# Kernel optimization log

Measured on AMD Instinct MI355X. Metric: run time of the kernel, lower is better.

Reference implementation:

```python
"""Two-layer bidirectional hybrid encoder trunk with parallel head groups (Hymba-style).

Each layer: x -> RMSNorm -> ONE combined input projection whose columns are split between
  * an MLA head group (DeepSeek-V3 multi-head latent attention: low-rank q latent, low-rank
    compressed kv latent, decoupled shared rotary key), dense bidirectional softmax attention
    swept over 128-query blocks, and
  * a GLA head group (gated linear attention with low-rank data-dependent decay, chunked form),
    run once forward and once backward with separate decay parameters, directions summed,
    per-head RMSNorm,
each branch multiplied by its own SiLU gate path (Mamba-block widening), concatenated over head
groups, ONE output projection, residual add; then a Gemma-3n-style per-layer input embedding
p[i] is projected to D_MODEL, gated by sigmoid(W * RMSNorm(residual)) and added. Final RMSNorm.

Inputs: x (BATCH, SEQ, D_MODEL) f32, p (DEPTH, BATCH, SEQ, PLE_DIM) f32,
positions (BATCH, SEQ) int32, per-layer weights stacked on a leading DEPTH axis.
Output: (BATCH, SEQ, D_MODEL).
"""
import jax, jax.numpy as jnp
from jax import lax

D_MODEL = 1024
BATCH = 8
SEQ = 4096
DEPTH = 2

PLE_DIM = 256
EPS = 1e-6

MLA_HEADS = 4
MLA_Q_RANK = 384
MLA_KV_RANK = 256
MLA_NOPE = 128
MLA_ROPE = 64
MLA_V = 128
MLA_WIDTH = MLA_HEADS * MLA_V
ROPE_THETA = 10000.0
Q_BLOCK = 128

GLA_HEADS = 4
GLA_DK = 64
GLA_DV = 128
GLA_WIDTH = GLA_HEADS * GLA_DV
GLA_GATE_RANK = 16
GLA_TAU = 16.0
GLA_CHUNK = 64

D_MIX = MLA_WIDTH + GLA_WIDTH

IN_SPLITS = (
    MLA_Q_RANK,
    MLA_KV_RANK,
    MLA_ROPE,
    MLA_WIDTH,
    GLA_HEADS * GLA_DK,
    GLA_HEADS * GLA_DK,
    GLA_WIDTH,
    GLA_GATE_RANK,
    GLA_GATE_RANK,
    GLA_WIDTH,
)
D_IN = sum(IN_SPLITS)


def rmsnorm(x, g):
    xf = x.astype(jnp.float32)
    y = xf * lax.rsqrt(jnp.mean(xf * xf, axis=-1, keepdims=True) + EPS)
    return (y * g.astype(jnp.float32)).astype(x.dtype)


def split_cols(u, sizes):
    out, start = [], 0
    for s in sizes:
        out.append(u[..., start:start + s])
        start += s
    return out


def apply_rope(x, pos):
    half = MLA_ROPE // 2
    inv = ROPE_THETA ** (-jnp.arange(half, dtype=jnp.float32) / half)
    ang = pos.astype(jnp.float32)[..., None] * inv
    cos, sin = jnp.cos(ang), jnp.sin(ang)
    if x.ndim == 4:
        cos, sin = cos[:, :, None, :], sin[:, :, None, :]
    xf = x.astype(jnp.float32)
    x1, x2 = xf[..., :half], xf[..., half:]
    return jnp.concatenate([x1 * cos - x2 * sin, x1 * sin + x2 * cos], axis=-1).astype(x.dtype)


def mla_branch(c_q, c_kv, k_rope, pos, q_norm, w_uq, kv_norm, w_ukv):
    B, S, _ = c_q.shape
    q = (rmsnorm(c_q, q_norm) @ w_uq).reshape(B, S, MLA_HEADS, MLA_NOPE + MLA_ROPE)
    q_nope = q[..., :MLA_NOPE]
    q_rope = apply_rope(q[..., MLA_NOPE:], pos)
    kv = (rmsnorm(c_kv, kv_norm) @ w_ukv).reshape(B, S, MLA_HEADS, MLA_NOPE + MLA_V)
    k_nope, v = kv[..., :MLA_NOPE], kv[..., MLA_NOPE:]
    k_r = apply_rope(k_rope, pos)
    scale = (MLA_NOPE + MLA_ROPE) ** -0.5
    nb = S // Q_BLOCK
    qn_b = q_nope.reshape(B, nb, Q_BLOCK, MLA_HEADS, MLA_NOPE).transpose(1, 0, 2, 3, 4)
    qr_b = q_rope.reshape(B, nb, Q_BLOCK, MLA_HEADS, MLA_ROPE).transpose(1, 0, 2, 3, 4)

    def block(args):
        qn, qr = args
        s = (jnp.einsum('bqhd,bkhd->bhqk', qn, k_nope)
             + jnp.einsum('bqhr,bkr->bhqk', qr, k_r))
        prob = jax.nn.softmax(s.astype(jnp.float32) * scale, axis=-1).astype(v.dtype)
        return jnp.einsum('bhqk,bkhd->bqhd', prob, v)

    o = lax.map(block, (qn_b, qr_b))
    return o.transpose(1, 0, 2, 3, 4).reshape(B, S, MLA_WIDTH)


def gla_chunked(q, k, v, log_a):
    """Causal (in scan direction) gated linear attention, chunked form.
    q,k,log_a: (B,S,H,DK); v: (B,S,H,DV) -> (B,S,H,DV).
    o_t = sum_{s<=t} (q_t * prod_{r=s+1..t} a_r) . k_s  v_s
    """
    B, S, H, DK = q.shape
    DV = v.shape[-1]
    C = GLA_CHUNK
    N = S // C

    def to_chunks(t):
        return t.astype(jnp.float32).reshape(B, N, C, H, -1).transpose(1, 0, 3, 2, 4)

    qc, kc, vc, gc = to_chunks(q), to_chunks(k), to_chunks(v), to_chunks(log_a)
    b = jnp.cumsum(gc, axis=-2)
    ref = b[..., C // 2 - 1:C // 2, :]
    q_in = qc * jnp.exp(b - ref)
    k_in = kc * jnp.exp(ref - b)
    mask = jnp.tril(jnp.ones((C, C), dtype=bool))
    A = jnp.where(mask, jnp.einsum('nbhid,nbhjd->nbhij', q_in, k_in), 0.0)
    o_intra = jnp.einsum('nbhij,nbhjv->nbhiv', A, vc)

    b_last = b[..., -1:, :]
    q_inter = qc * jnp.exp(b)
    k_state = kc * jnp.exp(b_last - b)
    decay = jnp.exp(b_last[..., 0, :])

    def step(state, inp):
        qi, ki, vi, di = inp
        o = jnp.einsum('bhid,bhdv->bhiv', qi, state)
        state = state * di[..., None] + jnp.einsum('bhjd,bhjv->bhdv', ki, vi)
        return state, o

    s0 = jnp.zeros((B, H, DK, DV), jnp.float32)
    _, o_inter = lax.scan(step, s0, (q_inter, k_state, vc, decay))
    o = o_intra + o_inter
    return o.transpose(1, 0, 3, 2, 4).reshape(B, S, H, DV).astype(v.dtype)


def gla_branch(q, k, v, lr_f, lr_b, w_g_f, b_g_f, w_g_b, b_g_b, out_norm):
    B, S, _ = q.shape
    q = (q * GLA_DK ** -0.5).reshape(B, S, GLA_HEADS, GLA_DK)
    k = k.reshape(B, S, GLA_HEADS, GLA_DK)
    v = v.reshape(B, S, GLA_HEADS, GLA_DV)
    la_f = (jax.nn.log_sigmoid((lr_f @ w_g_f + b_g_f).astype(jnp.float32)) / GLA_TAU)
    la_b = (jax.nn.log_sigmoid((lr_b @ w_g_b + b_g_b).astype(jnp.float32)) / GLA_TAU)
    la_f = la_f.reshape(B, S, GLA_HEADS, GLA_DK)
    la_b = la_b.reshape(B, S, GLA_HEADS, GLA_DK)
    o_f = gla_chunked(q, k, v, la_f)
    flip = lambda t: jnp.flip(t, axis=1)
    o_b = flip(gla_chunked(flip(q), flip(k), flip(v), flip(la_b)))
    o = rmsnorm(o_f + o_b, out_norm)
    return o.reshape(B, S, GLA_WIDTH)


def setup_inputs(seed: int = 0) -> dict:
    key = jax.random.key(seed)
    ks = jax.random.split(key, 24)
    nrm = lambda k, shape, fan_in: jax.random.normal(k, shape, jnp.float32) * fan_in ** -0.5
    gain = lambda k, shape: 1.0 + 0.02 * jax.random.normal(k, shape, jnp.float32)
    L = DEPTH
    x = jax.random.normal(ks[0], (BATCH, SEQ, D_MODEL), jnp.float32)
    p = jax.random.normal(ks[1], (DEPTH, BATCH, SEQ, PLE_DIM), jnp.float32)
    offs = jax.random.randint(ks[2], (BATCH, 1), 0, 1024, dtype=jnp.int32)
    positions = offs + jnp.arange(SEQ, dtype=jnp.int32)[None, :]
    return {
        "x": x,
        "p": p,
        "positions": positions,
        "ln_mix": gain(ks[3], (L, D_MODEL)),
        "w_in": nrm(ks[4], (L, D_MODEL, D_IN), D_MODEL),
        "mla_q_norm": gain(ks[5], (L, MLA_Q_RANK)),
        "w_uq": nrm(ks[6], (L, MLA_Q_RANK, MLA_HEADS * (MLA_NOPE + MLA_ROPE)), MLA_Q_RANK),
        "mla_kv_norm": gain(ks[7], (L, MLA_KV_RANK)),
        "w_ukv": nrm(ks[8], (L, MLA_KV_RANK, MLA_HEADS * (MLA_NOPE + MLA_V)), MLA_KV_RANK),
        "gla_w_gate_fwd": nrm(ks[9], (L, GLA_GATE_RANK, GLA_HEADS * GLA_DK), GLA_GATE_RANK),
        "gla_b_gate_fwd": 0.1 * jax.random.normal(ks[10], (L, GLA_HEADS * GLA_DK), jnp.float32),
        "gla_w_gate_bwd": nrm(ks[11], (L, GLA_GATE_RANK, GLA_HEADS * GLA_DK), GLA_GATE_RANK),
        "gla_b_gate_bwd": 0.1 * jax.random.normal(ks[12], (L, GLA_HEADS * GLA_DK), jnp.float32),
        "gla_out_norm": gain(ks[13], (L, GLA_DV)),
        "w_out": nrm(ks[14], (L, D_MIX, D_MODEL), D_MIX),
        "ple_norm": gain(ks[15], (L, D_MODEL)),
        "w_ple_gate": nrm(ks[16], (L, D_MODEL, D_MODEL), D_MODEL),
        "w_ple_proj": nrm(ks[17], (L, PLE_DIM, D_MODEL), PLE_DIM),
        "final_norm": gain(ks[18], (D_MODEL,)),
    }


def reference(x, p, positions, ln_mix, w_in, mla_q_norm, w_uq, mla_kv_norm, w_ukv,
              gla_w_gate_fwd, gla_b_gate_fwd, gla_w_gate_bwd, gla_b_gate_bwd,
              gla_out_norm, w_out, ple_norm, w_ple_gate, w_ple_proj, final_norm):
    h = x
    for i in range(DEPTH):
        u = rmsnorm(h, ln_mix[i]) @ w_in[i]
        (c_q, c_kv, k_rope, gate_a, gq, gk, gv, lr_f, lr_b, gate_g) = split_cols(u, IN_SPLITS)
        y_mla = mla_branch(c_q, c_kv, k_rope, positions,
                           mla_q_norm[i], w_uq[i], mla_kv_norm[i], w_ukv[i]) * jax.nn.silu(gate_a)
        y_gla = gla_branch(gq, gk, gv, lr_f, lr_b,
                           gla_w_gate_fwd[i], gla_b_gate_fwd[i],
                           gla_w_gate_bwd[i], gla_b_gate_bwd[i],
                           gla_out_norm[i]) * jax.nn.silu(gate_g)
        h = h + jnp.concatenate([y_mla, y_gla], axis=-1) @ w_out[i]
        gate = jax.nn.sigmoid(rmsnorm(h, ple_norm[i]) @ w_ple_gate[i])
        h = h + gate * (p[i] @ w_ple_proj[i])
    return rmsnorm(h, final_norm)
```

## Files before the change

### kernel.hip

```cpp
#include <hip/hip_runtime.h>
#include <hip/hip_cooperative_groups.h>
#include <cstdio>
#include <cstdint>
namespace cg = cooperative_groups;

__device__ __forceinline__ int tid_now(int wid_s) { int l; asm volatile("v_mbcnt_lo_u32_b32 %0, -1, 0\n\tv_mbcnt_hi_u32_b32 %0, -1, %0" : "=v"(l)); return (wid_s << 6) | l; }
__device__ __forceinline__ float shx(float v, int lane, int mask) { return __builtin_bit_cast(float, __builtin_amdgcn_ds_bpermute((lane ^ mask) << 2, __builtin_bit_cast(int, v))); }
namespace pg8 {
#define PG8_LAS __attribute__((address_space(3)))
typedef unsigned short bf16_t;
typedef short bf16x8 __attribute__((ext_vector_type(8)));
typedef float f32x4 __attribute__((ext_vector_type(4)));
typedef unsigned u32x4 __attribute__((ext_vector_type(4)));
constexpr int BM = 256, BK = 64, HALF = 128, HTB = HALF * BK * 2  , STAGE_BYTES = 8 * HTB, NXCD = 8, WGM = 8;

__host__ __device__ __forceinline__ int lds_byte(int r, int c) { const int st = (r >> 4) * 2 + (c >> 5), rr = r & 15, cc = c & 31, ob = rr * 64 + cc * 2; return st * 1024 + (ob ^ (((ob >> 9) & 1) << 5)); }
__host__ __device__ __forceinline__ void stage_rc(int b, int& R, int& C) { const int st = b / 1024, sb = b % 1024, swz = sb ^ (((sb >> 9) & 1) << 5); R = (st >> 1) * 16 + swz / 64; C = (st & 1) * 32 + (swz % 64) / 2; }
__host__ __device__ __forceinline__ int perm32(int rho) { const int n = rho >> 4, i = rho & 15; return 8 * (i >> 2) + 4 * n + (i & 3); }

struct Unit { int pm, pn; };
struct Gemm { const bf16_t* A; const bf16_t* Bt; int M, N, K; };

struct StaticOrder {
    int nM, nN, nwg, G, c;
// ... 175 lines not shown
    }
    if (n < 512) { const int h = n >> 7, j = n & 127; return h * 256 + j; }
    { const int m = n - 512, h = m >> 7, j = m & 127; return h * 256 + 128 + j; }
}
__device__ __forceinline__ void conv_w(const float* __restrict__ src, int K, int Nsrc, bf16_t* __restrict__ dst, int Ndst, const float* __restrict__ gain, int mode, int gtid, int gsz) {
    const int total = Ndst * (K / 8);
    for (int idx = gtid; idx < total; idx += gsz) {
        const int n = idx % Ndst, k0 = (idx / Ndst) * 8; float sc; const int s = wmap(mode, n, sc);
        float v[8];
#pragma unroll
        for (int j = 0; j < 8; ++j) v[j] = (s >= 0) ? src[(size_t)(k0 + j) * Nsrc + s] * (gain ? gain[k0 + j] : 1.f) * sc : 0.f;
        u32x4 w; w.x = cvt_pk_bf16(v[0], v[1]); w.y = cvt_pk_bf16(v[2], v[3]); w.z = cvt_pk_bf16(v[4], v[5]); w.w = cvt_pk_bf16(v[6], v[7]);
        *(u32x4*)(dst + (size_t)n * K + k0) = w;
    }
}
__device__ __forceinline__ void conv_w_tiled(const float* __restrict__ src, int K, int Nsrc, bf16_t* __restrict__ dst, int Ndst, const float* __restrict__ gain, int mode, float* tile, int tid, int first, int stride) {
    const int ntn = Ndst >> 6, nt = ntn * (K >> 6);
    const int nn = tid & 63, kq = tid >> 6, nn2 = tid >> 3, kseg = tid & 7;
    for (int t = first; t < nt; t += stride) {
        const int n0 = (t % ntn) * 64, k0 = (t / ntn) * 64;
        float sc; const int sidx = wmap(mode, n0 + nn, sc);
        float v[8];
#pragma unroll
        for (int i = 0; i < 8; ++i) v[i] = (sidx >= 0) ? src[(size_t)(k0 + kq + 8 * i) * Nsrc + sidx] * sc : 0.f;
#pragma unroll
        for (int i = 0; i < 8; ++i) tile[(kq + 8 * i) * 65 + nn] = v[i];
        __syncthreads();
        float o[8];
#pragma unroll
        for (int j = 0; j < 8; ++j) o[j] = tile[(kseg * 8 + j) * 65 + nn2] * (gain ? gain[k0 + kseg * 8 + j] : 1.f);
        u32x4 w; w.x = cvt_pk_bf16(o[0], o[1]); w.y = cvt_pk_bf16(o[2], o[3]); w.z = cvt_pk_bf16(o[4], o[5]); w.w = cvt_pk_bf16(o[6], o[7]);
        *(u32x4*)(dst + (size_t)(n0 + nn2) * K + k0 + kseg * 8) = w;
        __syncthreads();
    }
}
__device__ __forceinline__ void conv_layer_weights(const Params& P, int l, float* tile, int tid, int first, int stride) {
    unsigned char* wb = P.ws + WS_W + l * W_LSTRIDE;
    conv_w_tiled(P.w_in + (size_t)l * DM * DIN, 1024, DIN, (bf16_t*)(wb + WO_IN), DINP, P.ln_mix + l * 1024, 1, tile, tid, first, stride);
    conv_w_tiled(P.w_uq + (size_t)l * 384 * 768, 384, 768, (bf16_t*)(wb + WO_UQ), 768, P.q_norm + l * 384, 2, tile, tid, first, stride);
    conv_w_tiled(P.w_ukv + (size_t)l * 256 * 1024, 256, 1024, (bf16_t*)(wb + WO_UKV), 1024, P.kv_norm + l * 256, 3, tile, tid, first, stride);
    conv_w_tiled(P.w_pp + (size_t)l * 256 * 1024, 256, 1024, (bf16_t*)(wb + WO_PP), 1024, nullptr, 0, tile, tid, first, stride);
    conv_w_tiled(P.w_out + (size_t)l * 1024 * 1024, 1024, 1024, (bf16_t*)(wb + WO_OUT), 1024, nullptr, 0, tile, tid, first, stride);
    conv_w_tiled(P.w_pg + (size_t)l * 1024 * 1024, 1024, 1024, (bf16_t*)(wb + WO_PG), 1024, P.ple_norm + l * 1024, 0, tile, tid, first, stride);
}
__device__ __forceinline__ void prologue(const Params& P, int wid_s, float* tile) {
    const int tid = tid_now(wid_s); const int gtid = blockIdx.x * 512 + tid, gsz = gridDim.x * 512;
    unsigned char* ws = P.ws;
    conv_layer_weights(P, 0, tile, tid, blockIdx.x, gridDim.x);
    { f32x2* R = (f32x2*)(ws + WS_ROPE);
      for (int i = gtid; i < T * 32; i += gsz) { const int row = i >> 5, k = i & 31; const float inv = powf(10000.f, -(float)k / 32.f); const float ang = (float)P.pos[row] * inv;
        double rev = (double)ang * 0.15915494309189535; rev -= floor(rev); const float rf = (float)rev;
        f32x2 cs; cs.x = __builtin_amdgcn_cosf(rf); cs.y = __builtin_amdgcn_sinf(rf); R[i] = cs; } }
    { bf16_t* XB = (bf16_t*)(ws + WS_XBA); float* SS = (float*)(ws + WS_SSA); const int lane = tid & 63, gw = gtid >> 6, nw = gsz >> 6;
      for (int row = gw; row < T; row += nw) { float sacc = 0.f; f32x4 va[2], vb[2];
#pragma unroll
        for (int it = 0; it < 2; ++it) { const int col = it * 512 + lane * 8; va[it] = *(const f32x4*)(P.x + (size_t)row * 1024 + col); vb[it] = *(const f32x4*)(P.x + (size_t)row * 1024 + col + 4); }
#pragma unroll
        for (int it = 0; it < 2; ++it) { const int col = it * 512 + lane * 8; sacc += dot4(va[it]) + dot4(vb[it]); *(u32x4*)(XB + (size_t)row * 1024 + col) = pack8(va[it], vb[it]); }
#pragma unroll
        for (int o = 32; o >= 1; o >>= 1) sacc += shx(sacc, lane, o);
        if (lane < 16) SS[(size_t)row * 16 + lane] = (lane == 0) ? sacc : 0.f; } }
}

#define GAS1 __attribute__((address_space(1)))
__device__ __forceinline__ void gst16(void* p, u32x4 v) { *(GAS1 u32x4*)p = v; }
__device__ __forceinline__ void gst16f(void* p, f32x4 v) { *(GAS1 f32x4*)p = v; }
__device__ __forceinline__ void gst4f(void* p, float v) { *(GAS1 float*)p = v; }
__device__ __forceinline__ f32x4 gld16f(const void* p) { return *(const GAS1 f32x4*)p; }
__device__ __forceinline__ u32x4 gld16(const void* p) { return *(const GAS1 u32x4*)p; }
__device__ __forceinline__ void unpack8(u32x4 w, f32x4& a, f32x4& b) {
    a[0] = __builtin_bit_cast(float, w.x << 16); a[1] = __builtin_bit_cast(float, w.x & 0xffff0000u); a[2] = __builtin_bit_cast(float, w.y << 16); a[3] = __builtin_bit_cast(float, w.y & 0xffff0000u);
    b[0] = __builtin_bit_cast(float, w.z << 16); b[1] = __builtin_bit_cast(float, w.z & 0xffff0000u); b[2] = __builtin_bit_cast(float, w.w << 16); b[3] = __builtin_bit_cast(float, w.w & 0xffff0000u);
}
__device__ __forceinline__ void row_rstd(float (&rs)[2][4], const float* __restrict__ Pp, int stride, int off, int np, float invdim, int row0, int fq, int ln_) {
    f32x4 v[2][4];
#pragma unroll
    for (int ai = 0; ai < 2; ++ai)
#pragma unroll
        for (int m = 0; m < 4; ++m) v[ai][m] = (4 * fq < np) ? gld16f(Pp + (size_t)(row0 + ai * 128 + m * 16) * stride + off + 4 * fq) : (f32x4){0.f, 0.f, 0.f, 0.f};
#pragma unroll
    for (int ai = 0; ai < 2; ++ai)
#pragma unroll
        for (int m = 0; m < 4; ++m) { float s = (v[ai][m][0] + v[ai][m][1]) + (v[ai][m][2] + v[ai][m][3]);
            s += shx(s, ln_, 16); s += shx(s, ln_, 32); rs[ai][m] = rsqrtf(s * invdim + EPS); }
}
__device__ __forceinline__ void rope8(f32x4& v0, f32x4& v1, const f32x2* __restrict__ rp) {
    const f32x4 c01 = gld16f(rp), c23 = gld16f(rp + 2);
    f32x4 o0, o1;
    o0[0] = v0[0] * c01[0] - v0[1] * c01[1]; o0[1] = v0[0] * c01[1] + v0[1] * c01[0];
    o0[2] = v0[2] * c01[2] - v0[3] * c01[3]; o0[3] = v0[2] * c01[3] + v0[3] * c01[2];
    o1[0] = v1[0] * c23[0] - v1[1] * c23[1]; o1[1] = v1[0] * c23[1] + v1[1] * c23[0];
    o1[2] = v1[2] * c23[2] - v1[3] * c23[3]; o1[3] = v1[2] * c23[3] + v1[3] * c23[2];
    v0 = o0; v1 = o1;
}
struct Epi1 {
    static constexpr bool PERM = true, AFTER_DRAIN = false;
    unsigned char* wsb;
    __device__ __forceinline__ void operator()(const f32x4 (&acc)[2][2][4][2], const pg8::Unit& u, int wr, int wc, int fr, int fq) const {
        const int ln_ = tid_now(0) & 63; fr = ln_ & 15; fq = ln_ >> 4;
        unsigned char* ws = wsb; asm volatile("" : "+s"(ws));
        const float* SS = (const float*)(ws + WS_SSA); const f32x2* rope = (const f32x2*)(ws + WS_ROPE); float* SSC = (float*)(ws + WS_SSC);
        bf16_t* CQ = (bf16_t*)(ws + WS_CQ); bf16_t* CKV = (bf16_t*)(ws + WS_CKV); bf16_t* K = (bf16_t*)(ws + WS_K); bf16_t* LR = (bf16_t*)(ws + WS_LR); bf16_t* GA = (bf16_t*)(ws + WS_GA);
        bf16_t* GQ = (bf16_t*)(ws + WS_GQ); bf16_t* GK = (bf16_t*)(ws + WS_GK); bf16_t* GV = (bf16_t*)(ws + WS_GV); bf16_t* GG = (bf16_t*)(ws + WS_GG);
        const int row0 = u.pm * 256 + wr * 64 + fr; float rs[2][4]; row_rstd(rs, SS, 16, 0, 16, 1.f / 1024.f, row0, fq, ln_);
        const int hc = wc * 32 + fq * 8;
#pragma unroll
        for (int bj = 0; bj < 2; ++bj) { const int hf = u.pn * 2 + bj;
#pragma unroll
            for (int ai = 0; ai < 2; ++ai)
#pragma unroll
                for (int m = 0; m < 4; ++m) { const size_t row = (size_t)(row0 + ai * 128 + m * 16); const float r = rs[ai][m];
                    f32x4 v0 = acc[ai][bj][m][0] * r, v1 = acc[ai][bj][m][1] * r;
                    if (hf < 5) { float ss = dot4(v0) + dot4(v1); ss += shx(ss, ln_, 16); ss += shx(ss, ln_, 32); const u32x4 w = pack8(v0, v1);
                        if (hf < 3) { gst16(CQ + row * 384 + hf * 128 + hc, w); if (fq == 0) gst4f(SSC + (row * 32 + hf * 4 + wc), ss); }
// ... 206 lines not shown
  pv_one<0>(o[0], vb, pa0, pa1, pa2, pa3); pv_one<1>(o[1], vb, pa0, pa1, pa2, pa3); pv_one<2>(o[2], vb, pa0, pa1, pa2, pa3); pv_one<3>(o[3], vb, pa0, pa1, pa2, pa3);
}
__device__ __forceinline__ void attn_unit(const bf16_t* __restrict__ Qb, const bf16_t* __restrict__ Kh, const bf16_t* __restrict__ Vh,
                                          const bf16_t* __restrict__ Gb, bf16_t* __restrict__ Ob, int seq, char* lds, int wid_s) {
  const int tid = tid_now(wid_s), wid = tid >> 6, lane = tid & 63, r32 = lane & 31, hi = lane >> 5;
  char* V_lds = lds; char* K_lds = lds + 2 * SHM_V;
  float* ws = (float*)(lds + 2 * SHM_V + 2 * SHM_K) + wid * 64; float* li_l = ws; float* al_l = ws + 32;
  float m_reg = -1e30f, l_reg = 0; f32x16 o[4] = {}; bf16x8 qr[12];
  const bf16_t* Qw = Qb + (size_t)(wid * QBLK + r32) * LDQ + hi * 8;
#pragma unroll
  for (int d0 = 0; d0 < 12; ++d0) qr[d0] = *(const bf16x8*)(Qw + d0 * 16);
  const int sr = tid >> 4, sc = (tid & 15) * 8, vst0 = v_st(sr, sc), vst1 = v_st(32 + sr, sc);
  const int kc0 = tid, kc1 = tid + 512, kc2 = tid + 1024;
  const int kr0 = kc0 / 24, kr1 = kc1 / 24, kr2 = kc2 / 24, kq0 = (kc0 % 24) * 8, kq1 = (kc1 % 24) * 8, kq2 = (kc2 % 24) * 8;
  const int kst0 = KSWZ(kr0, kq0 * 2), kst1 = KSWZ(kr1, kq1 * 2), kst2 = KSWZ(kr2, kq2 * 2);
  const int kg0 = kr0 * LDK + kq0, kg1 = kr1 * LDK + kq1, kg2 = kr2 * LDK + kq2;
  const int vb0 = (int)(uintptr_t)V_lds + v_rd_base(lane);
  bf16x8 vs0, vs1, ks0, ks1, ks2;
#define SLOAD(k0) do { vs0 = *(const bf16x8*)(Vh + (size_t)((k0) + sr) * LDV + sc); vs1 = *(const bf16x8*)(Vh + (size_t)((k0) + 32 + sr) * LDV + sc); \
    const bf16_t* kp_ = Kh + (size_t)(k0) * LDK; ks0 = *(const bf16x8*)(kp_ + kg0); ks1 = *(const bf16x8*)(kp_ + kg1); ks2 = *(const bf16x8*)(kp_ + kg2); } while (0)
#define SWRITE(b) do { *(bf16x8*)(V_lds + (b) * SHM_V + vst0) = vs0; *(bf16x8*)(V_lds + (b) * SHM_V + vst1) = vs1; \
    *(bf16x8*)(K_lds + (b) * SHM_K + kst0) = ks0; *(bf16x8*)(K_lds + (b) * SHM_K + kst1) = ks1; *(bf16x8*)(K_lds + (b) * SHM_K + kst2) = ks2; } while (0)
#define SWAIT() asm volatile("s_waitcnt vmcnt(0)" ::: "memory")
#define RESC(a) do { if (__any((a) < 1.f)) { if (hi == 0) al_l[r32] = (a); asm volatile("s_waitcnt lgkmcnt(0)" ::: "memory"); \
    _Pragma("unroll") for (int d = 0; d < 4; ++d) _Pragma("unroll") for (int r = 0; r < 16; ++r) o[d][r] *= al_l[crow(r, hi)]; } } while (0)
  f32x16 pA0, pA1, pB0, pB1; float mnA, mnB, alA, alB; bf16x8 pa0, pa1, pa2, pa3; const int NT = seq / KVBLK;
  SLOAD(0); SWAIT(); SWRITE(0); __syncthreads();
  qkt(pA0, pA1, K_lds, qr, r32, hi); partialSM(pA0, pA1, m_reg, mnA, alA);
  SLOAD(KVBLK); SWAIT(); SWRITE(1); __syncthreads();
  for (int j = 1; j + 1 < NT; j += 2) {
    SBAR(); qkt(pB0, pB1, K_lds + SHM_K, qr, r32, hi);
    finishSM(pA0, pA1, alA, l_reg, pa0, pa1, pa2, pa3); SBAR();
    SLOAD((j + 1) * KVBLK); SBAR();
    pv_d0(o, vb0, pa0, pa1, pa2, pa3); partialSM(pB0, pB1, m_reg, mnB, alB);
    __syncthreads(); SWAIT(); SWRITE(0);
    RESC(alB); __syncthreads();
    SBAR(); qkt(pA0, pA1, K_lds, qr, r32, hi);
    finishSM(pB0, pB1, alB, l_reg, pa0, pa1, pa2, pa3); SBAR();
    SLOAD((j + 2) * KVBLK); SBAR();
    pv_d0(o, vb0 + SHM_V, pa0, pa1, pa2, pa3); partialSM(pA0, pA1, m_reg, mnA, alA);
    __syncthreads(); SWAIT(); SWRITE(1);
    RESC(alA); __syncthreads();
  }
  SBAR(); qkt(pB0, pB1, K_lds + SHM_K, qr, r32, hi);
  finishSM(pA0, pA1, alA, l_reg, pa0, pa1, pa2, pa3); SBAR();
  pv_d0(o, vb0, pa0, pa1, pa2, pa3); partialSM(pB0, pB1, m_reg, mnB, alB);
  __syncthreads(); RESC(alB);
  finishSM(pB0, pB1, alB, l_reg, pa0, pa1, pa2, pa3); SBAR();
  pv_d0(o, vb0 + SHM_V, pa0, pa1, pa2, pa3);
  if (hi == 0) li_l[r32] = l_reg; asm volatile("s_waitcnt lgkmcnt(0)" ::: "memory");
  float rli[16];
#pragma unroll
  for (int r = 0; r < 16; ++r) rli[r] = __builtin_amdgcn_rcpf(li_l[crow(r, hi)]);
  { bf16_t* ost = (bf16_t*)(lds + 92160) + wid * (32 * 136);
#pragma unroll
    for (int r = 0; r < 16; ++r)
#pragma unroll
      for (int d0 = 0; d0 < 4; ++d0) ost[crow(r, hi) * 136 + d0 * 32 + r32] = (bf16_t)f2bf(o[d0][r] * rli[r]);
    asm volatile("s_waitcnt lgkmcnt(0)" ::: "memory");
#pragma unroll
    for (int j = 0; j < 8; ++j) { const int chunk = j * 64 + lane, row = chunk >> 4, c8 = (chunk & 15) * 8;
      const bf16x8 v = *(const bf16x8*)(ost + row * 136 + c8); const bf16x8 g = *(const bf16x8*)(Gb + (size_t)(wid * QBLK + row) * 512 + c8);
      u32x4 w; w.x = cvtpk(bf2f((unsigned short)v[0]) * bf2f((unsigned short)g[0]), bf2f((unsigned short)v[1]) * bf2f((unsigned short)g[1]));
      w.y = cvtpk(bf2f((unsigned short)v[2]) * bf2f((unsigned short)g[2]), bf2f((unsigned short)v[3]) * bf2f((unsigned short)g[3]));
      w.z = cvtpk(bf2f((unsigned short)v[4]) * bf2f((unsigned short)g[4]), bf2f((unsigned short)v[5]) * bf2f((unsigned short)g[5]));
      w.w = cvtpk(bf2f((unsigned short)v[6]) * bf2f((unsigned short)g[6]), bf2f((unsigned short)v[7]) * bf2f((unsigned short)g[7]));
      *(u32x4*)(Ob + (size_t)(wid * QBLK + row) * 1024 + c8) = w; } }
  __syncthreads();
#undef SLOAD
#undef SWRITE
#undef SWAIT
#undef RESC
}
}

namespace gla {
constexpr int LS = 72;
constexpr int O_QS = 0, O_KS = 8192, O_LR = 16384, O_TOT = 18432, O_DEC = 20480, O_QIN = 20736, O_KIN = O_QIN + 9216, O_QINTER = O_KIN + 9216, O_KST = O_QINTER + 9216,
              O_AM = O_KST + 9216, O_ST = O_AM + 9216, O_VT = O_ST + 18432, O_OUTS = O_VT + 18432, LDS_END = O_OUTS + 64 * 136 * 2;
__device__ __forceinline__ f32x4 mma16(const bf16_t* Ap, const bf16_t* Bp, f32x4 acc) {
    acc = __builtin_amdgcn_mfma_f32_16x16x32_bf16(*(const bf16x8*)Ap, *(const bf16x8*)Bp, acc, 0, 0, 0);
    acc = __builtin_amdgcn_mfma_f32_16x16x32_bf16(*(const bf16x8*)(Ap + 32), *(const bf16x8*)(Bp + 32), acc, 0, 0, 0);
    return acc;
}
__device__ __forceinline__ void stream(const Params& P, int layer, int sid, char* lds, int wid_s) {
    const int b = sid >> 3, h = (sid >> 1) & 3, dir = sid & 1;
    const int tid = tid_now(wid_s), lane = tid & 63, w = tid >> 6, d = lane, g = w, fr = lane & 15, fq = lane >> 4;
    unsigned char* ws = P.ws;
    const bf16_t* GQ = (const bf16_t*)(ws + WS_GQ) + h * 64; const bf16_t* GK = (const bf16_t*)(ws + WS_GK) + h * 64; const bf16_t* GV = (const bf16_t*)(ws + WS_GV) + h * 128;
    const bf16_t* LR = (const bf16_t*)(ws + WS_LR) + dir * 16;
    bf16_t* OUT = dir ? (bf16_t*)(ws + WS_OB) + h * 128 : (bf16_t*)(ws + WS_Y) + 512 + h * 128; const int ostride = dir ? 512 : 1024;
    float wreg[16];
    { const float* wg = (dir ? P.wgb : P.wgf) + layer * 16 * 256 + h * 64 + d;
#pragma unroll
      for (int r = 0; r < 16; ++r) wreg[r] = wg[r * 256]; }
    const float bias = (dir ? P.bgb : P.bgf)[layer * 256 + h * 64 + d];
    bf16_t* Qs = (bf16_t*)(lds + O_QS); bf16_t* Ks = (bf16_t*)(lds + O_KS); bf16_t* LRs = (bf16_t*)(lds + O_LR); float* TOT = (float*)(lds + O_TOT); float* DEC = (float*)(lds + O_DEC);
    bf16_t* QIN = (bf16_t*)(lds + O_QIN); bf16_t* KIN = (bf16_t*)(lds + O_KIN); bf16_t* QINTER = (bf16_t*)(lds + O_QINTER); bf16_t* KST = (bf16_t*)(lds + O_KST);
    bf16_t* AM = (bf16_t*)(lds + O_AM); bf16_t* ST = (bf16_t*)(lds + O_ST); bf16_t* VT = (bf16_t*)(lds + O_VT); bf16_t* OUTS = (bf16_t*)(lds + O_OUTS);
    f32x4 st[4];
#pragma unroll
    for (int m = 0; m < 4; ++m) st[m] = (f32x4){0.f, 0.f, 0.f, 0.f};
    const int qtok = tid >> 3, qc8 = tid & 7, vtok = tid & 63, vc8 = tid >> 6, ltok = tid >> 1, lhalf = tid & 1;
    const size_t tb = (size_t)b * SEQ;
#define ACT(step, tokp) (tb + (dir ? (63 - (step)) * 64 + (63 - (tokp)) : (step) * 64 + (tokp)))
    bf16x8 rq, rk, rv0, rv1, rl;
#define PREFETCH(step) do { const size_t tq_ = ACT(step, qtok), tv_ = ACT(step, vtok); \
        rq = *(const bf16x8*)(GQ + tq_ * 256 + qc8 * 8); rk = *(const bf16x8*)(GK + tq_ * 256 + qc8 * 8); \
        rv0 = *(const bf16x8*)(GV + tv_ * 512 + vc8 * 8); rv1 = *(const bf16x8*)(GV + tv_ * 512 + 64 + vc8 * 8); \
        if (tid < 128) rl = *(const bf16x8*)(LR + ACT(step, ltok) * 32 + lhalf * 8); } while (0)
    PREFETCH(0);
    for (int step = 0; step < 64; ++step) {
        *(bf16x8*)(Qs + qtok * 64 + qc8 * 8) = rq; *(bf16x8*)(Ks + qtok * 64 + qc8 * 8) = rk;
        if (tid < 128) *(bf16x8*)(LRs + ltok * 16 + lhalf * 8) = rl;
#pragma unroll
        for (int e = 0; e < 8; ++e) { VT[(vc8 * 8 + e) * LS + vtok] = (bf16_t)rv0[e]; VT[(64 + vc8 * 8 + e) * LS + vtok] = (bf16_t)rv1[e]; }
        __syncthreads();
        if (step + 1 < 64) PREFETCH(step + 1);
        float bb[8];
#pragma unroll
// ... 14 lines not shown
              QIN[tok * LS + d] = (bf16_t)f2bf(q * __expf(bj - ref)); KIN[tok * LS + d] = (bf16_t)f2bf(k * __expf(ref - bj)); QINTER[tok * LS + d] = (bf16_t)f2bf(q * __expf(bj));
              kst[j] = k * __expf(blast - bj); }
          u32x4 kw; kw.x = cvt_pk_bf16(kst[0], kst[1]); kw.y = cvt_pk_bf16(kst[2], kst[3]); kw.z = cvt_pk_bf16(kst[4], kst[5]); kw.w = cvt_pk_bf16(kst[6], kst[7]);
          *(u32x4*)(KST + d * LS + 8 * g) = kw; }
        if (g == 0) DEC[d] = __expf(blast);
#pragma unroll
        for (int m = 0; m < 4; ++m) { f32x2 sw; ((unsigned*)&sw)[0] = cvt_pk_bf16(st[m][0], st[m][1]); ((unsigned*)&sw)[1] = cvt_pk_bf16(st[m][2], st[m][3]);
            *(f32x2*)(ST + (16 * w + fr) * LS + 16 * m + 4 * fq) = sw; }
        __syncthreads();
#pragma unroll
        for (int e = 0; e < 2; ++e) { const int tile = 2 * w + e, mi = tile >> 2, nj = tile & 3;
            f32x4 a = mma16(QIN + (16 * mi + fr) * LS + fq * 8, KIN + (16 * nj + fr) * LS + fq * 8, (f32x4){0.f, 0.f, 0.f, 0.f});
#pragma unroll
            for (int jj = 0; jj < 4; ++jj) { const int i = 16 * mi + 4 * fq + jj, j = 16 * nj + fr; AM[i * LS + j] = (bf16_t)f2bf(j <= i ? a[jj] : 0.f); } }
        f32x4 oacc[4];
#pragma unroll
        for (int m = 0; m < 4; ++m) oacc[m] = mma16(QINTER + (16 * m + fr) * LS + fq * 8, ST + (16 * w + fr) * LS + fq * 8, (f32x4){0.f, 0.f, 0.f, 0.f});
#pragma unroll
        for (int m = 0; m < 4; ++m) { const f32x4 dc = *(const f32x4*)(DEC + 16 * m + 4 * fq); st[m] = mma16(KST + (16 * m + fr) * LS + fq * 8, VT + (16 * w + fr) * LS + fq * 8, st[m] * dc); }
        __syncthreads();
#pragma unroll
        for (int m = 0; m < 4; ++m) { oacc[m] = mma16(AM + (16 * m + fr) * LS + fq * 8, VT + (16 * w + fr) * LS + fq * 8, oacc[m]);
#pragma unroll
            for (int jj = 0; jj < 4; ++jj) { const int i = 16 * m + 4 * fq + jj; OUTS[i * 136 + 16 * w + fr] = (bf16_t)f2bf(oacc[m][jj]); } }
        __syncthreads();
#pragma unroll
        for (int q = 0; q < 2; ++q) { const int chunk = tid + q * 512, row = chunk >> 4, c8 = (chunk & 15) * 8;
            *(bf16x8*)(OUT + ACT(step, row) * ostride + c8) = *(const bf16x8*)(OUTS + row * 136 + c8); }
    }
#undef ACT
#undef PREFETCH
}
__device__ __forceinline__ void combine(const Params& P, int layer, int wid_s, int cb, int ncb) {
    unsigned char* ws = P.ws; bf16_t* Y = (bf16_t*)(ws + WS_Y); const bf16_t* OB = (const bf16_t*)(ws + WS_OB); const bf16_t* GG = (const bf16_t*)(ws + WS_GG);
    const int tid = tid_now(wid_s), lane = tid & 63, gw = (cb * 512 + tid) >> 6, nw = (ncb * 512) >> 6, c0 = lane * 8;
    float gn[8];
#pragma unroll
    for (int e = 0; e < 8; ++e) gn[e] = P.gla_norm[layer * 128 + (c0 & 127) + e];
    for (int row = gw; row < T; row += nw) {
        const bf16x8 a = *(const bf16x8*)(Y + (size_t)row * 1024 + 512 + c0), bq = *(const bf16x8*)(OB + (size_t)row * 512 + c0), gg = *(const bf16x8*)(GG + (size_t)row * 512 + c0);
        float v[8]; float ss = 0.f;
#pragma unroll
        for (int e = 0; e < 8; ++e) { v[e] = bf2f((unsigned short)a[e]) + bf2f((unsigned short)bq[e]); ss += v[e] * v[e]; }
        ss += shx(ss, lane, 1); ss += shx(ss, lane, 2); ss += shx(ss, lane, 4); ss += shx(ss, lane, 8);
        const float r = rsqrtf(ss * (1.f / 128.f) + EPS);
#pragma unroll
        for (int e = 0; e < 8; ++e) v[e] = v[e] * r * gn[e] * bf2f((unsigned short)gg[e]);
        u32x4 wv; wv.x = cvt_pk_bf16(v[0], v[1]); wv.y = cvt_pk_bf16(v[2], v[3]); wv.z = cvt_pk_bf16(v[4], v[5]); wv.w = cvt_pk_bf16(v[6], v[7]);
        *(u32x4*)(Y + (size_t)row * 1024 + 512 + c0) = wv;
    }
}
}

constexpr int LDS_BYTES = 163840;
static_assert(att::SHM_ATTN <= LDS_BYTES && gla::LDS_END <= LDS_BYTES && pg8::STAGE_BYTES <= LDS_BYTES, "LDS map");

template <class Epi> __device__ __forceinline__ void run_gemm(unsigned char* lds, const bf16_t* A, const bf16_t* Bt, int N, int K, const Epi& E, int wid_s, int Gov = 0, int cov = 0) {
    pg8::Gemm g; g.A = A; g.Bt = Bt; g.M = T; g.N = N; g.K = K;
    int G_ = Gov ? Gov : (int)gridDim.x, c_ = Gov ? cov : (int)blockIdx.x; asm volatile("" : "+s"(G_), "+s"(c_));
    pg8::StaticOrder S; S.init(T, N, G_, c_);
#ifndef NO_GEMM
    pg8::gemm_phase<Epi, pg8::StaticOrder, true, false>((PG8_LAS unsigned char*)lds, g, S, E, wid_s);
#endif
}

#define KP ((const volatile __attribute__((address_space(4))) Params*)__builtin_amdgcn_kernarg_segment_ptr())
__device__ __forceinline__ Params load_params() {
    Params L; L.x = KP->x; L.p = KP->p; L.pos = KP->pos; L.ln_mix = KP->ln_mix; L.w_in = KP->w_in; L.q_norm = KP->q_norm; L.w_uq = KP->w_uq; L.kv_norm = KP->kv_norm; L.w_ukv = KP->w_ukv;
    L.wgf = KP->wgf; L.bgf = KP->bgf; L.wgb = KP->wgb; L.bgb = KP->bgb; L.gla_norm = KP->gla_norm; L.w_out = KP->w_out; L.ple_norm = KP->ple_norm; L.w_pg = KP->w_pg; L.w_pp = KP->w_pp;
    L.final_norm = KP->final_norm; L.out = KP->out; L.ws = KP->ws; return L;
}

__device__ __forceinline__ void grid_bar(int idx, int wid_s) {
    __syncthreads();
    if (tid_now(wid_s) == 0) {
        unsigned* bar = (unsigned*)(KP->ws + WS_END);
        const unsigned gen = (unsigned)idx * gridDim.x;
        __builtin_amdgcn_fence(__ATOMIC_RELEASE, "agent"); asm volatile("s_waitcnt vmcnt(0)" ::: "memory");
        __hip_atomic_fetch_add(bar, 1u, __ATOMIC_RELAXED, __HIP_MEMORY_SCOPE_AGENT);
        while (__hip_atomic_load(bar, __ATOMIC_RELAXED, __HIP_MEMORY_SCOPE_AGENT) < gen) __builtin_amdgcn_s_sleep(40);
        __builtin_amdgcn_fence(__ATOMIC_ACQUIRE, "agent"); asm volatile("s_waitcnt vmcnt(0)" ::: "memory");
    }
    __syncthreads();
}
__global__ void __launch_bounds__(512, 2) hymba_fwd(Params Punused) {
    extern __shared__ __attribute__((aligned(16))) unsigned char lds[];
    cg::grid_group grid = cg::this_grid();
    const int wid_s = __builtin_amdgcn_readfirstlane(threadIdx.x >> 6);
    { const Params P = load_params(); prologue(P, wid_s, (float*)lds); }
    grid.sync();
    for (int l = 0; l < 2; ++l) {
        {
            unsigned char* ws = KP->ws; unsigned char* wb = ws + WS_W + l * W_LSTRIDE;
            Epi1 E; E.wsb = ws; run_gemm(lds, (const bf16_t*)(ws + WS_XBA), (const bf16_t*)(wb + WO_IN), DINP, 1024, E, wid_s);
        }
        grid_bar(l * 5 + 1, wid_s);
        {
            unsigned char* ws = KP->ws; unsigned char* wb = ws + WS_W + l * W_LSTRIDE;
            EpiQ EQ; EQ.wsb = ws; run_gemm(lds, (const bf16_t*)(ws + WS_CQ), (const bf16_t*)(wb + WO_UQ), 768, 384, EQ, wid_s);
            EpiKV EK; EK.wsb = ws; run_gemm(lds, (const bf16_t*)(ws + WS_CKV), (const bf16_t*)(wb + WO_UKV), 1024, 256, EK, wid_s);
        }
        grid_bar(l * 5 + 2, wid_s);
        {
            int G = gridDim.x, c = blockIdx.x; asm volatile("" : "+s"(G), "+s"(c));
#ifndef NO_GLA
            if (c < 64) {
                const Params P = load_params(); gla::stream(P, l, c, (char*)lds, wid_s);
                __syncthreads();
                if (tid_now(wid_s) == 0) { unsigned* gb = (unsigned*)(P.ws + WS_END + 3072) + l * 16;
                    __builtin_amdgcn_fence(__ATOMIC_RELEASE, "agent"); asm volatile("s_waitcnt vmcnt(0)" ::: "memory"); __hip_atomic_fetch_add(gb, 1u, __ATOMIC_RELAXED, __HIP_MEMORY_SCOPE_AGENT);
                    while (__hip_atomic_load(gb, __ATOMIC_RELAXED, __HIP_MEMORY_SCOPE_AGENT) < 64u) __builtin_amdgcn_s_sleep(2);
                    __builtin_amdgcn_fence(__ATOMIC_ACQUIRE, "agent"); asm volatile("s_waitcnt vmcnt(0)" ::: "memory"); }
                __syncthreads();
                gla::combine(P, l, wid_s, c, 64);
            }
#endif
            __syncthreads();
            if (c >= 64) {
            unsigned char* ws = KP->ws;
            bf16_t* Qb = (bf16_t*)(ws + WS_Q); bf16_t* Kb = (bf16_t*)(ws + WS_K); bf16_t* Vb = (bf16_t*)(ws + WS_V); bf16_t* GA = (bf16_t*)(ws + WS_GA); bf16_t* Y = (bf16_t*)(ws + WS_Y);
            unsigned* qctr = (unsigned*)(ws + WS_END + 256) + l * 8 * 16;
            volatile int* slot = (volatile int*)(lds + 90112);
            const int x0 = c & 7;
            for (int qi = 0; qi < 8; ++qi) { const int xq = (x0 + qi) & 7;
                for (;;) {
                    if (tid_now(wid_s) == 0) *slot = (int)__hip_atomic_fetch_add(qctr + 16 * xq, 1u, __ATOMIC_RELAXED, __HIP_MEMORY_SCOPE_AGENT);
                    __syncthreads();
                    const int u = __builtin_amdgcn_readfirstlane(*slot);
                    __syncthreads();
                    if (u >= 64) break;
                    const int bh = xq * 4 + (u >> 4), qb = u & 15, b = bh >> 2, h = bh & 3; const size_t r0 = (size_t)b * SEQ + qb * 256;
#ifndef NO_ATTN
                    att::attn_unit(Qb + r0 * 768 + h * 192, Kb + (size_t)b * SEQ * 768 + h * 192, Vb + (size_t)b * SEQ * 512 + h * 128, GA + r0 * 512 + h * 128, Y + r0 * 1024 + h * 128, SEQ, (char*)lds, wid_s);
#endif
                }
            }
                { unsigned* pctr = (unsigned*)(ws + WS_END + 3584) + l * 16; const float* psrc = KP->p + (size_t)l * T * 256; bf16_t* PBl = (bf16_t*)(ws + WS_PB) + (size_t)l * T * 256;
                  for (;;) {
                    if (tid_now(wid_s) == 0) *slot = (int)__hip_atomic_fetch_add(pctr, 1u, __ATOMIC_RELAXED, __HIP_MEMORY_SCOPE_AGENT);
                    __syncthreads();
                    const int ch = __builtin_amdgcn_readfirstlane(*slot);
                    __syncthreads();
                    if (ch >= 64) break;
                    const size_t base = (size_t)ch * (T * 256 / 64) + (size_t)tid_now(wid_s) * 8;
#pragma unroll 1
                    for (int it = 0; it < 32; it += 4) { f32x4 a[4], b[4];
#pragma unroll
                        for (int t = 0; t < 4; ++t) { const size_t o = base + (size_t)(it + t) * 4096; a[t] = *(const f32x4*)(psrc + o); b[t] = *(const f32x4*)(psrc + o + 4); }
#pragma unroll
                        for (int t = 0; t < 4; ++t) { const size_t o = base + (size_t)(it + t) * 4096; *(u32x4*)(PBl + o) = pack8(a[t], b[t]); } }
                  } }
                if (l == 0) {
                    unsigned* wctr = (unsigned*)(ws + WS_END + 3840);
                    for (;;) {
                        if (tid_now(wid_s) == 0) *slot = (int)__hip_atomic_fetch_add(wctr, 1u, __ATOMIC_RELAXED, __HIP_MEMORY_SCOPE_AGENT);
                        __syncthreads();
                        const int ch = __builtin_amdgcn_readfirstlane(*slot);
                        __syncthreads();
                        if (ch >= 64) break;
                        const Params P = load_params(); conv_layer_weights(P, 1, (float*)lds, tid_now(wid_s), ch, 64);
                    }
                }
            }
        }
        grid_bar(l * 5 + 3, wid_s);
        {
            unsigned char* ws = KP->ws; unsigned char* wb = ws + WS_W + l * W_LSTRIDE;
            { EpiPP EP; EP.PPd = (bf16_t*)KP->out; run_gemm(lds, (const bf16_t*)(ws + WS_PB) + (size_t)l * T * 256, (const bf16_t*)(wb + WO_PP), 1024, 256, EP, wid_s); }
            EpiOut EO; EO.HIN = l == 0 ? KP->x : nullptr; EO.wsb = ws; run_gemm(lds, (const bf16_t*)(ws + WS_Y), (const bf16_t*)(wb + WO_OUT), 1024, 1024, EO, wid_s);
        }
        grid_bar(l * 5 + 4, wid_s);
        {
            unsigned char* ws = KP->ws; unsigned char* wb = ws + WS_W + l * W_LSTRIDE;
            EpiPle EG; EG.PPd = (const bf16_t*)KP->out; EG.wsb = ws; run_gemm(lds, (const bf16_t*)(ws + WS_XBB), (const bf16_t*)(wb + WO_PG), 1024, 1024, EG, wid_s);
        }
        grid_bar(l * 5 + 5, wid_s);
    }
    {
        const Params P = load_params(); const float* SSA = (const float*)(P.ws + WS_SSA); const bf16_t* XA = (const bf16_t*)(P.ws + WS_XBA);
        const int tid = tid_now(wid_s), lane = tid & 63, gw = (blockIdx.x * 512 + tid) >> 6, nw = (gridDim.x * 512) >> 6;
        f32x4 ga[2], gb2[2];
#pragma unroll
        for (int it = 0; it < 2; ++it) { ga[it] = *(const f32x4*)(P.final_norm + it * 512 + lane * 8); gb2[it] = *(const f32x4*)(P.final_norm + it * 512 + lane * 8 + 4); }
        for (int row = gw; row < T; row += nw) { float s = SSA[(size_t)row * 16 + (lane & 15)]; u32x4 w[2];
#pragma unroll
            for (int it = 0; it < 2; ++it) w[it] = *(const u32x4*)(XA + (size_t)row * 1024 + it * 512 + lane * 8);
            s += shx(s, lane, 1); s += shx(s, lane, 2); s += shx(s, lane, 4); s += shx(s, lane, 8); const float r = rsqrtf(s * (1.f / 1024.f) + EPS);
#pragma unroll
            for (int it = 0; it < 2; ++it) { f32x4 a, b; unpack8(w[it], a, b); float* po = P.out + (size_t)row * 1024 + it * 512 + lane * 8;
                *(f32x4*)po = a * r * ga[it]; *(f32x4*)(po + 4) = b * r * gb2[it]; } }
    }
}

extern "C" void kernel_launch(void* const* d_in, const int* in_sizes, int n_in, void* d_out, int out_size, void* d_ws, size_t ws_size, hipStream_t stream) {
    static int grid_blocks = 0;
    if (n_in != 19 || ws_size < WS_END + 4096) { fprintf(stderr, "kernel_launch: unexpected inputs (n_in %d, ws %zu)\n", n_in, ws_size); return; }
    if (!grid_blocks) {
        if (hipFuncSetAttribute((const void*)hymba_fwd, hipFuncAttributeMaxDynamicSharedMemorySize, LDS_BYTES) != hipSuccess) { fprintf(stderr, "hipFuncSetAttribute failed\n"); return; }
        int dev = 0, cus = 0, per_cu = 0; hipGetDevice(&dev); hipDeviceGetAttribute(&cus, hipDeviceAttributeMultiprocessorCount, dev);
        if (hipOccupancyMaxActiveBlocksPerMultiprocessor(&per_cu, (const void*)hymba_fwd, 512, LDS_BYTES) != hipSuccess || per_cu < 1) { fprintf(stderr, "occupancy query failed\n"); return; }
        grid_blocks = cus;
    }
    Params P{};
    P.x = (const float*)d_in[0]; P.p = (const float*)d_in[1]; P.pos = (const int*)d_in[2]; P.ln_mix = (const float*)d_in[3]; P.w_in = (const float*)d_in[4]; P.q_norm = (const float*)d_in[5];
    P.w_uq = (const float*)d_in[6]; P.kv_norm = (const float*)d_in[7]; P.w_ukv = (const float*)d_in[8]; P.wgf = (const float*)d_in[9]; P.bgf = (const float*)d_in[10]; P.wgb = (const float*)d_in[11];
    P.bgb = (const float*)d_in[12]; P.gla_norm = (const float*)d_in[13]; P.w_out = (const float*)d_in[14]; P.ple_norm = (const float*)d_in[15]; P.w_pg = (const float*)d_in[16]; P.w_pp = (const float*)d_in[17];
    P.final_norm = (const float*)d_in[18]; P.out = (float*)d_out; P.ws = (unsigned char*)d_ws;
    if (hipMemsetAsync((char*)d_ws + WS_END, 0, 4096, stream) != hipSuccess) { fprintf(stderr, "memset failed\n"); return; }
    void* args[] = {&P};
    hipError_t e = hipLaunchCooperativeKernel((const void*)hymba_fwd, dim3(grid_blocks), dim3(512), args, LDS_BYTES, stream);
    if (e != hipSuccess) fprintf(stderr, "cooperative launch failed: %s (grid %d)\n", hipGetErrorString(e), grid_blocks);
}
```

Baseline: 2.248 ms.

## Write attention output directly, shrink LDS, retune barrier sleep and row vectorization

The attention epilogue no longer stages normalized output in LDS before gating. Each lane now multiplies by the SiLU gate and writes bf16 values directly to global memory, giving narrower, less coalesced stores. Dropping that staging buffer lets the dynamic LDS allocation shrink from 160 KB to 128 KB. The spin-wait sleep in the GLA combine barrier is lengthened, and the prologue and final-norm row loops switch from 8-wide to 4-wide per-lane access.

```diff
diff --git a/kernel.hip b/kernel.hip
--- a/kernel.hip
+++ b/kernel.hip
@@ -251,14 +251,13 @@
         double rev = (double)ang * 0.15915494309189535; rev -= floor(rev); const float rf = (float)rev;
         f32x2 cs; cs.x = __builtin_amdgcn_cosf(rf); cs.y = __builtin_amdgcn_sinf(rf); R[i] = cs; } }
     { bf16_t* XB = (bf16_t*)(ws + WS_XBA); float* SS = (float*)(ws + WS_SSA); const int lane = tid & 63, gw = gtid >> 6, nw = gsz >> 6;
-      for (int row = gw; row < T; row += nw) { float sacc = 0.f; f32x4 va[2], vb[2];
-#pragma unroll
-        for (int it = 0; it < 2; ++it) { const int col = it * 512 + lane * 8; va[it] = *(const f32x4*)(P.x + (size_t)row * 1024 + col); vb[it] = *(const f32x4*)(P.x + (size_t)row * 1024 + col + 4); }
-#pragma unroll
-        for (int it = 0; it < 2; ++it) { const int col = it * 512 + lane * 8; sacc += dot4(va[it]) + dot4(vb[it]); *(u32x4*)(XB + (size_t)row * 1024 + col) = pack8(va[it], vb[it]); }
-#pragma unroll
-        for (int o = 32; o >= 1; o >>= 1) sacc += shx(sacc, lane, o);
-        if (lane < 16) SS[(size_t)row * 16 + lane] = (lane == 0) ? sacc : 0.f; } }
+      for (int row = gw; row < T; row += nw) { float s = 0.f;
+#pragma unroll
+        for (int it = 0; it < 4; ++it) { const int col = it * 256 + lane * 4; const f32x4 v = *(const f32x4*)(P.x + (size_t)row * 1024 + col); s += dot4(v);
+          f32x2 o; ((unsigned*)&o)[0] = cvt_pk_bf16(v[0], v[1]); ((unsigned*)&o)[1] = cvt_pk_bf16(v[2], v[3]); *(f32x2*)(XB + (size_t)row * 1024 + col) = o; }
+#pragma unroll
+        for (int o = 32; o >= 1; o >>= 1) s += shx(s, lane, o);
+        if (lane < 16) SS[(size_t)row * 16 + lane] = (lane == 0) ? s : 0.f; } }
 }
 
 #define GAS1 __attribute__((address_space(1)))
@@ -571,20 +570,10 @@
   float rli[16];
 #pragma unroll
   for (int r = 0; r < 16; ++r) rli[r] = __builtin_amdgcn_rcpf(li_l[crow(r, hi)]);
-  { bf16_t* ost = (bf16_t*)(lds + 92160) + wid * (32 * 136);
-#pragma unroll
-    for (int r = 0; r < 16; ++r)
-#pragma unroll
-      for (int d0 = 0; d0 < 4; ++d0) ost[crow(r, hi) * 136 + d0 * 32 + r32] = (bf16_t)f2bf(o[d0][r] * rli[r]);
-    asm volatile("s_waitcnt lgkmcnt(0)" ::: "memory");
-#pragma unroll
-    for (int j = 0; j < 8; ++j) { const int chunk = j * 64 + lane, row = chunk >> 4, c8 = (chunk & 15) * 8;
-      const bf16x8 v = *(const bf16x8*)(ost + row * 136 + c8); const bf16x8 g = *(const bf16x8*)(Gb + (size_t)(wid * QBLK + row) * 512 + c8);
-      u32x4 w; w.x = cvtpk(bf2f((unsigned short)v[0]) * bf2f((unsigned short)g[0]), bf2f((unsigned short)v[1]) * bf2f((unsigned short)g[1]));
-      w.y = cvtpk(bf2f((unsigned short)v[2]) * bf2f((unsigned short)g[2]), bf2f((unsigned short)v[3]) * bf2f((unsigned short)g[3]));
-      w.z = cvtpk(bf2f((unsigned short)v[4]) * bf2f((unsigned short)g[4]), bf2f((unsigned short)v[5]) * bf2f((unsigned short)g[5]));
-      w.w = cvtpk(bf2f((unsigned short)v[6]) * bf2f((unsigned short)g[6]), bf2f((unsigned short)v[7]) * bf2f((unsigned short)g[7]));
-      *(u32x4*)(Ob + (size_t)(wid * QBLK + row) * 1024 + c8) = w; } }
+#pragma unroll
+  for (int r = 0; r < 16; ++r) { const int orow = wid * QBLK + crow(r, hi);
+#pragma unroll
+    for (int d0 = 0; d0 < 4; ++d0) { const float g = bf2f(Gb[(size_t)orow * 512 + d0 * 32 + r32]); Ob[(size_t)orow * 1024 + d0 * 32 + r32] = (bf16_t)f2bf(o[d0][r] * rli[r] * g); } }
   __syncthreads();
 #undef SLOAD
 #undef SWRITE
@@ -705,7 +694,7 @@
 }
 }
 
-constexpr int LDS_BYTES = 163840;
+constexpr int LDS_BYTES = 131072;
 static_assert(att::SHM_ATTN <= LDS_BYTES && gla::LDS_END <= LDS_BYTES && pg8::STAGE_BYTES <= LDS_BYTES, "LDS map");
 
 template <class Epi> __device__ __forceinline__ void run_gemm(unsigned char* lds, const bf16_t* A, const bf16_t* Bt, int N, int K, const Epi& E, int wid_s, int Gov = 0, int cov = 0) {
@@ -762,7 +751,7 @@
                 __syncthreads();
                 if (tid_now(wid_s) == 0) { unsigned* gb = (unsigned*)(P.ws + WS_END + 3072) + l * 16;
                     __builtin_amdgcn_fence(__ATOMIC_RELEASE, "agent"); asm volatile("s_waitcnt vmcnt(0)" ::: "memory"); __hip_atomic_fetch_add(gb, 1u, __ATOMIC_RELAXED, __HIP_MEMORY_SCOPE_AGENT);
-                    while (__hip_atomic_load(gb, __ATOMIC_RELAXED, __HIP_MEMORY_SCOPE_AGENT) < 64u) __builtin_amdgcn_s_sleep(2);
+                    while (__hip_atomic_load(gb, __ATOMIC_RELAXED, __HIP_MEMORY_SCOPE_AGENT) < 64u) __builtin_amdgcn_s_sleep(24);
                     __builtin_amdgcn_fence(__ATOMIC_ACQUIRE, "agent"); asm volatile("s_waitcnt vmcnt(0)" ::: "memory"); }
                 __syncthreads();
                 gla::combine(P, l, wid_s, c, 64);
@@ -832,16 +821,15 @@
     {
         const Params P = load_params(); const float* SSA = (const float*)(P.ws + WS_SSA); const bf16_t* XA = (const bf16_t*)(P.ws + WS_XBA);
         const int tid = tid_now(wid_s), lane = tid & 63, gw = (blockIdx.x * 512 + tid) >> 6, nw = (gridDim.x * 512) >> 6;
-        f32x4 ga[2], gb2[2];
-#pragma unroll
-        for (int it = 0; it < 2; ++it) { ga[it] = *(const f32x4*)(P.final_norm + it * 512 + lane * 8); gb2[it] = *(const f32x4*)(P.final_norm + it * 512 + lane * 8 + 4); }
-        for (int row = gw; row < T; row += nw) { float s = SSA[(size_t)row * 16 + (lane & 15)]; u32x4 w[2];
-#pragma unroll
-            for (int it = 0; it < 2; ++it) w[it] = *(const u32x4*)(XA + (size_t)row * 1024 + it * 512 + lane * 8);
+        f32x4 gn[4];
+#pragma unroll
+        for (int it = 0; it < 4; ++it) gn[it] = *(const f32x4*)(P.final_norm + it * 256 + lane * 4);
+        for (int row = gw; row < T; row += nw) { float s = SSA[(size_t)row * 16 + (lane & 15)];
             s += shx(s, lane, 1); s += shx(s, lane, 2); s += shx(s, lane, 4); s += shx(s, lane, 8); const float r = rsqrtf(s * (1.f / 1024.f) + EPS);
 #pragma unroll
-            for (int it = 0; it < 2; ++it) { f32x4 a, b; unpack8(w[it], a, b); float* po = P.out + (size_t)row * 1024 + it * 512 + lane * 8;
-                *(f32x4*)po = a * r * ga[it]; *(f32x4*)(po + 4) = b * r * gb2[it]; } }
+            for (int it = 0; it < 4; ++it) { const size_t o = (size_t)row * 1024 + it * 256 + lane * 4; const f32x2 w = *(const f32x2*)(XA + o); const unsigned w0 = ((const unsigned*)&w)[0], w1 = ((const unsigned*)&w)[1];
+                f32x4 v; v[0] = __builtin_bit_cast(float, w0 << 16); v[1] = __builtin_bit_cast(float, w0 & 0xffff0000u); v[2] = __builtin_bit_cast(float, w1 << 16); v[3] = __builtin_bit_cast(float, w1 & 0xffff0000u);
+                *(f32x4*)(P.out + o) = v * r * gn[it]; } }
     }
 }
 
```

After: 2.233 ms. About the same (-0.7%).
